# Performance work log

Measured on AMD Instinct MI355X. Metric: run time of the kernel, lower is better.

Reference implementation:

```python
"""Bidirectional hybrid encoder trunk: DEPTH layers, each a single pre-RMSNorm mixer sub-layer with
parallel head groups (Hymba-style) plus a Gemma-3n style per-layer input embedding.

One combined input projection D_MODEL -> IN_WIDTH is partitioned among three head groups that all read
the same normalised residual stream:
  A: chunked spatial-gating MLP (gMLP SGU, 4 heads x 128 ch, full 128x128 position mixing per chunk)
  B: short gated convolution (LFM2 style, 4 channel groups x 128, centred depthwise width-3 conv)
  C: multi-head latent attention (DeepSeek style, 8 heads, kv latent rank 512, decoupled shared rotary key,
     per-head QK RMS norm, dense bidirectional softmax swept over 128-query blocks)
Each branch has its own SiLU gate path (Mamba-block widening); gated branch outputs are RMS-normalised per
group, concatenated (A|B|C = MIX width) and mapped back by one output projection.

Inputs:  x (BATCH, SEQ, D_MODEL) f32, p (DEPTH, BATCH, SEQ, 256) f32, positions (BATCH, SEQ) int32,
         per-layer parameters stacked on a leading DEPTH axis.
Output:  (BATCH, SEQ, D_MODEL) residual stream after DEPTH layers.
"""
import jax, jax.numpy as jnp
from jax import lax
import numpy as np

D_MODEL = 2048
BATCH = 2
SEQ = 8192
DEPTH = 4

PLE_DIM = 256
EPS = 1e-6
MIX = D_MODEL

CHUNK = 128
A_HEAD = 128
A_WIDTH = MIX // 4
A_HEADS = A_WIDTH // A_HEAD

B_WIDTH = MIX // 4
CONV_W = 3

C_WIDTH = MIX - A_WIDTH - B_WIDTH
C_V = 128
C_HEADS = C_WIDTH // C_V
C_NOPE = 128
C_ROPE = 64
KV_RANK = 512
ROPE_BASE = 10000.0
Q_BLOCK = 128

IN_SPLITS = (A_WIDTH, A_WIDTH, A_WIDTH,
             B_WIDTH, B_WIDTH, B_WIDTH, B_WIDTH,
             C_HEADS * (C_NOPE + C_ROPE), KV_RANK, C_ROPE, C_WIDTH)
IN_WIDTH = 3 * A_WIDTH + 4 * B_WIDTH + C_HEADS * (C_NOPE + C_ROPE) + KV_RANK + C_ROPE + C_WIDTH


def rms_norm(x, g):
    x32 = x.astype(jnp.float32)
    y = x32 * lax.rsqrt(jnp.mean(x32 * x32, axis=-1, keepdims=True) + EPS)
    return y.astype(x.dtype) * g


def rope_tables(positions):
    inv = 1.0 / (ROPE_BASE ** (jnp.arange(0, C_ROPE, 2, dtype=jnp.float32) / C_ROPE))
    ang = positions.astype(jnp.float32)[..., None] * inv
    return jnp.cos(ang), jnp.sin(ang)


def apply_rope(x, cos, sin):
    half = x.shape[-1] // 2
    x1, x2 = x[..., :half], x[..., half:]
    out = jnp.concatenate([x1 * cos - x2 * sin, x2 * cos + x1 * sin], axis=-1)
    return out.astype(x.dtype)


def spatial_gating(u, v, z, v_gain, w_s, b_s):
    bsz, s_len, _ = u.shape
    v = rms_norm(v.reshape(bsz, s_len, A_HEADS, A_HEAD), v_gain)
    vc = v.reshape(bsz, s_len // CHUNK, CHUNK, A_HEADS, A_HEAD)
    s = jnp.einsum('hnm,bkmhc->bknhc', w_s, vc) + b_s.T[None, None, :, :, None]
    return u * s.reshape(bsz, s_len, A_WIDTH) * jax.nn.silu(z)


def short_conv(gate_b, gate_c, h, z, conv_w, conv_b):
    s_len = h.shape[1]
    pad = CONV_W // 2
    xp = jnp.pad(gate_c * h, ((0, 0), (pad, pad), (0, 0)))
    y = conv_b + sum(xp[:, j:j + s_len] * conv_w[j] for j in range(CONV_W))
    return gate_b * y * jax.nn.silu(z)


def latent_attention(q, c_kv, k_rope, z, cos, sin, kv_gain, w_ukv, qn_g, qr_g, kn_g, kr_g):
    bsz, s_len, _ = q.shape
    q = q.reshape(bsz, s_len, C_HEADS, C_NOPE + C_ROPE)
    q_nope = rms_norm(q[..., :C_NOPE], qn_g)
    q_rope = apply_rope(rms_norm(q[..., C_NOPE:], qr_g), cos[:, :, None], sin[:, :, None])
    kv = (rms_norm(c_kv, kv_gain) @ w_ukv).reshape(bsz, s_len, C_HEADS, C_NOPE + C_V)
    k_nope = rms_norm(kv[..., :C_NOPE], kn_g)
    v = kv[..., C_NOPE:]
    k_r = apply_rope(rms_norm(k_rope, kr_g), cos, sin)
    scale = (C_NOPE + C_ROPE) ** -0.5
    n_blk = s_len // Q_BLOCK

    def to_blocks(t):
        return jnp.moveaxis(t.reshape(bsz, n_blk, Q_BLOCK, *t.shape[2:]), 1, 0)

    def attend(blk):
        qn, qr = blk
        s = jnp.einsum('bqhd,bkhd->bhqk', qn, k_nope) + jnp.einsum('bqhr,bkr->bhqk', qr, k_r)
        w = jax.nn.softmax(s.astype(jnp.float32) * scale, axis=-1).astype(v.dtype)
        return jnp.einsum('bhqk,bkhd->bqhd', w, v)

    o = lax.map(attend, (to_blocks(q_nope), to_blocks(q_rope)))
    o = jnp.moveaxis(o, 0, 1).reshape(bsz, s_len, C_WIDTH)
    return o * jax.nn.silu(z)


def setup_inputs(seed: int = 0) -> dict:
    key = jax.random.key(seed)
    ks = jax.random.split(key, 24)
    f32 = jnp.float32

    def nrm(k, shape, scale):
        return jax.random.normal(k, shape, f32) * scale

    def gain(k, shape):
        return 1.0 + 0.01 * jax.random.normal(k, shape, f32)

    return {
        'x': jax.random.normal(ks[0], (BATCH, SEQ, D_MODEL), f32),
        'p': jax.random.normal(ks[1], (DEPTH, BATCH, SEQ, PLE_DIM), f32),
        'positions': jnp.broadcast_to(jnp.arange(SEQ, dtype=jnp.int32), (BATCH, SEQ)),
        'attn_norm': gain(ks[2], (DEPTH, D_MODEL)),
        'w_in': nrm(ks[3], (DEPTH, D_MODEL, IN_WIDTH), D_MODEL ** -0.5),
        'sgu_norm': gain(ks[4], (DEPTH, A_HEADS, A_HEAD)),
        'w_spatial': nrm(ks[5], (DEPTH, A_HEADS, CHUNK, CHUNK), CHUNK ** -0.5),
        'b_spatial': gain(ks[6], (DEPTH, A_HEADS, CHUNK)),
        'conv_w': nrm(ks[7], (DEPTH, CONV_W, B_WIDTH), CONV_W ** -0.5),
        'conv_b': nrm(ks[8], (DEPTH, B_WIDTH), 0.01),
        'kv_norm': gain(ks[9], (DEPTH, KV_RANK)),
        'w_ukv': nrm(ks[10], (DEPTH, KV_RANK, C_HEADS * (C_NOPE + C_V)), KV_RANK ** -0.5),
        'q_nope_norm': gain(ks[11], (DEPTH, C_NOPE)),
        'q_rope_norm': gain(ks[12], (DEPTH, C_ROPE)),
        'k_nope_norm': gain(ks[13], (DEPTH, C_NOPE)),
        'k_rope_norm': gain(ks[14], (DEPTH, C_ROPE)),
        'out_norm': gain(ks[15], (DEPTH, MIX)),
        'w_out': nrm(ks[16], (DEPTH, MIX, D_MODEL), MIX ** -0.5),
        'ple_norm': gain(ks[17], (DEPTH, D_MODEL)),
        'w_ple_gate': nrm(ks[18], (DEPTH, D_MODEL, D_MODEL), D_MODEL ** -0.5),
        'w_ple_proj': nrm(ks[19], (DEPTH, PLE_DIM, D_MODEL), PLE_DIM ** -0.5),
    }


def reference(x, p, positions, attn_norm, w_in, sgu_norm, w_spatial, b_spatial, conv_w, conv_b,
              kv_norm, w_ukv, q_nope_norm, q_rope_norm, k_nope_norm, k_rope_norm,
              out_norm, w_out, ple_norm, w_ple_gate, w_ple_proj):
    cos, sin = rope_tables(positions)
    split_pts = [int(c) for c in np.cumsum(IN_SPLITS)[:-1]]
    out_pts = [A_WIDTH, A_WIDTH + B_WIDTH]
    h = x
    for i in range(DEPTH):
        hn = rms_norm(h, attn_norm[i])
        proj = hn @ w_in[i]
        (a_u, a_v, a_z, b_b, b_c, b_h, b_z, c_q, c_kv, c_kr, c_z) = jnp.split(proj, split_pts, axis=-1)
        y_a = spatial_gating(a_u, a_v, a_z, sgu_norm[i], w_spatial[i], b_spatial[i])
        y_b = short_conv(b_b, b_c, b_h, b_z, conv_w[i], conv_b[i])
        y_c = latent_attention(c_q, c_kv, c_kr, c_z, cos, sin, kv_norm[i], w_ukv[i],
                               q_nope_norm[i], q_rope_norm[i], k_nope_norm[i], k_rope_norm[i])
        g_a, g_b, g_c = jnp.split(out_norm[i], out_pts)
        y = jnp.concatenate([rms_norm(y_a, g_a), rms_norm(y_b, g_b), rms_norm(y_c, g_c)], axis=-1)
        h = h + y @ w_out[i]
        gate = jax.nn.sigmoid(rms_norm(h, ple_norm[i]) @ w_ple_gate[i])
        h = h + gate * (p[i] @ w_ple_proj[i])
    return h
```

## Files before the change

### kernel.hip

```cpp
#include <hip/hip_runtime.h>
#include <hip/hip_cooperative_groups.h>
#include <cstdio>
#include <cstdint>
namespace cg = cooperative_groups;

constexpr int D_MODEL = 2048, BATCH = 2, SEQ = 8192, DEPTH = 4, T = BATCH * SEQ;
constexpr int PLE = 256, IN_W = 6720, LDP = 6912  ;
constexpr int OFF_AU = 0, OFF_AV = 512, OFF_AZ = 1024, OFF_BB = 1536, OFF_BC = 2048, OFF_BH = 2560, OFF_BZ = 3072,
              OFF_CQ = 3584, OFF_CKV = 5120, OFF_CKR = 5632, OFF_CZ = 5696;
constexpr float EPS = 1e-6f;
constexpr int NTHR = 512;
constexpr int YC = 0, YA = 1024, YB = 1536;

typedef unsigned short bf16_t;
typedef short bf16x8 __attribute__((ext_vector_type(8)));
typedef short s16x4 __attribute__((ext_vector_type(4)));
typedef float f32x4 __attribute__((ext_vector_type(4)));
typedef float f32x16 __attribute__((ext_vector_type(16)));
typedef unsigned u32x4 __attribute__((ext_vector_type(4)));
typedef unsigned u32x2 __attribute__((ext_vector_type(2)));

constexpr size_t SZ_WT_IN = (size_t)DEPTH * LDP * 2048 * 2, SZ_WT_UKV = (size_t)DEPTH * 2048 * 512 * 2, SZ_WT_SQ = (size_t)DEPTH * 2048 * 2048 * 2,
                 SZ_WT_PP = (size_t)DEPTH * 2048 * 256 * 2, SZ_PB = (size_t)DEPTH * T * 256 * 2, SZ_ACT = (size_t)T * 2048 * 2,
                 SZ_PROJ = (size_t)T * LDP * 2, SZ_CKVN = (size_t)T * 512 * 2, SZ_QK = (size_t)BATCH * 8 * SEQ * 192 * 2, SZ_ROPE = (size_t)T * 32 * 4;
constexpr size_t WS_WT_IN = 0, WS_WT_UKV = WS_WT_IN + SZ_WT_IN, WS_WT_OUT = WS_WT_UKV + SZ_WT_UKV, WS_WT_G = WS_WT_OUT + SZ_WT_SQ,
                 WS_WT_PP = WS_WT_G + SZ_WT_SQ, WS_PB = WS_WT_PP + SZ_WT_PP, WS_Y = WS_PB + SZ_PB  , WS_PROJ = WS_Y + SZ_ACT,
                 WS_PP = WS_PROJ + SZ_PROJ, WS_CKVN = WS_PP + SZ_ACT, WS_KV = WS_CKVN + SZ_CKVN, WS_Q = WS_KV + SZ_ACT, WS_K = WS_Q + SZ_QK,
                 WS_COS = WS_K + SZ_QK, WS_SIN = WS_COS + SZ_ROPE, WS_BAR = WS_SIN + SZ_ROPE, WS_SSQA = WS_BAR + 16384, WS_SSQC = WS_SSQA + (size_t)T * 4 * 4, WS_SSQ2 = WS_SSQC + (size_t)T * 8 * 4, WS_END = WS_SSQ2 + (size_t)T * 32 * 4;

struct Params {
    const float* x; const float* p; const int* positions; const float* attn_norm; const float* w_in; const float* sgu_norm; const float* w_spatial;
    const float* b_spatial; const float* conv_w; const float* conv_b; const float* kv_norm; const float* w_ukv; const float* q_nope_norm;
    const float* q_rope_norm; const float* k_nope_norm; const float* k_rope_norm; const float* out_norm; const float* w_out; const float* ple_norm;
    const float* w_ple_gate; const float* w_ple_proj; float* out; unsigned char* ws;
};

typedef const __attribute__((address_space(4))) Params* KPtr;
__device__ __forceinline__ KPtr kp_fresh() { KPtr k = (KPtr)__builtin_amdgcn_kernarg_segment_ptr(); asm volatile("" : "+s"(k)); return k; }
__device__ __forceinline__ int otid(int wv) { unsigned z = 0u; asm volatile("" : "+v"(z)); return (int)__builtin_amdgcn_mbcnt_hi(~0u, __builtin_amdgcn_mbcnt_lo(~0u, z)) + 64 * wv; }
__device__ __forceinline__ float bf2f(bf16_t u) { return __uint_as_float(((unsigned)u) << 16); }
__device__ __forceinline__ float bflo(unsigned w) { return __uint_as_float(w << 16); }
__device__ __forceinline__ float bfhi(unsigned w) { return __uint_as_float(w & 0xffff0000u); }
__device__ __forceinline__ unsigned cvt_pk_bf16(float lo, float hi) { unsigned r; asm volatile("v_cvt_pk_bf16_f32 %0, %1, %2" : "=v"(r) : "v"(lo), "v"(hi)); return r; }
__device__ __forceinline__ bf16_t f2bf(float f) { return (bf16_t)(cvt_pk_bf16(f, 0.f) & 0xffffu); }
__device__ __forceinline__ float wave_sum(float v) { v += __shfl_xor(v, 32); v += __shfl_xor(v, 16); v += __shfl_xor(v, 8); v += __shfl_xor(v, 4); v += __shfl_xor(v, 2); v += __shfl_xor(v, 1); return v; }
__device__ __forceinline__ float sum8(float v) { v += __shfl_xor(v, 4); v += __shfl_xor(v, 2); v += __shfl_xor(v, 1); return v; }
__device__ __forceinline__ float silu(float z) { return z / (1.f + __expf(-z)); }
__device__ __forceinline__ float sigmoidf(float z) { return 1.f / (1.f + __expf(-z)); }
__device__ __forceinline__ void unpack8(u32x4 w, float* f) { f[0] = bflo(w.x); f[1] = bfhi(w.x); f[2] = bflo(w.y); f[3] = bfhi(w.y); f[4] = bflo(w.z); f[5] = bfhi(w.z); f[6] = bflo(w.w); f[7] = bfhi(w.w); }
__device__ __forceinline__ u32x4 pack8(const float* f) { u32x4 w; w.x = cvt_pk_bf16(f[0], f[1]); w.y = cvt_pk_bf16(f[2], f[3]); w.z = cvt_pk_bf16(f[4], f[5]); w.w = cvt_pk_bf16(f[6], f[7]); return w; }

namespace pg8 {
#define PG8_LAS __attribute__((address_space(3)))
constexpr int BM = 256, BK = 64, HALF = 128, HTB = HALF * BK * 2, STAGE_BYTES = 8 * HTB, NXCD = 8, WGM = 8;
__host__ __device__ __forceinline__ int lds_byte(int r, int c) { const int st = (r >> 4) * 2 + (c >> 5), rr = r & 15, cc = c & 31, ob = rr * 64 + cc * 2; return st * 1024 + (ob ^ (((ob >> 9) & 1) << 5)); }
__host__ __device__ __forceinline__ void stage_rc(int b, int& R, int& C) { const int st = b / 1024, sb = b % 1024, swz = sb ^ (((sb >> 9) & 1) << 5); R = (st >> 1) * 16 + swz / 64; C = (st & 1) * 32 + (swz % 64) / 2; }
__host__ __device__ __forceinline__ int perm32(int rho) { const int n = rho >> 4, i = rho & 15; return 8 * (i >> 2) + 4 * n + (i & 3); }
struct Unit { int pm, pn; };
struct Gemm { const bf16_t* A; const bf16_t* Bt; int M, N, K; };
struct StaticOrder {
    int nM, nN, nwg, G, c;
    __device__ void init(int M, int N, int G_, int c_) { nM = M / BM; nN = N / BM; nwg = nM * nN; G = G_; c = c_; }
    __device__ bool next(int i, Unit& u) const {
        const long L = (long)i * G + c; if (L >= nwg) return false;
        int wgid = (int)L; { const int q = nwg / NXCD, r = nwg % NXCD, xcd = wgid % NXCD, off = wgid / NXCD; wgid = (xcd < r ? xcd * (q + 1) : r * (q + 1) + (xcd - r) * q) + off; }
        const int nig = WGM * nN, gid = wgid / nig, fm = gid * WGM, gsz = (nM - fm) < WGM ? (nM - fm) : WGM;
        u.pm = fm + ((wgid % nig) % gsz); u.pn = (wgid % nig) / gsz; return true;
    }
};
template <class Epi>
__device__ __forceinline__ void gemm_phase(PG8_LAS unsigned char* lds, const Gemm g, const StaticOrder& S, const Epi& E, int wv) {
    const int tid = otid(wv), wid = __builtin_amdgcn_readfirstlane(tid >> 6), lane = tid & 63, wr = wid >> 2, wc = wid & 3, fr = lane & 15, fq = lane >> 4;
    const int K = g.K, nt = K / BK;
    unsigned voffA[2], voffB[2];
#pragma unroll
    for (int i = 0; i < 2; ++i) { int R, C; stage_rc(tid * 16 + i * 8192, R, C); const int Rb = Epi::PERM ? ((R & ~31) + perm32(R & 31)) : R;
        voffA[i] = (unsigned)(R * K + C) * 2u; voffB[i] = (unsigned)(Rb * K + C) * 2u; }
    const size_t kstep = (size_t)(BK * 2);
    const size_t hstep = (size_t)HALF * K * 2;
    const size_t tstep = 2 * hstep;
    const unsigned ldsw = (unsigned)wid * 1024u;
// ... 68 lines not shown
#pragma unroll
            for (int b = 0; b < 2; ++b)
#pragma unroll
                for (int m = 0; m < 4; ++m)
#pragma unroll
                    for (int n = 0; n < 2; ++n) acc[a][b][m][n] = (f32x4){0.f, 0.f, 0.f, 0.f};
        cur = nxt; cA = nA; cB = nB; ++ui;
    }
    PG8_WAIT_V(0);
    if (wr == 0) PG8_BAR;
    PG8_BAR;
#undef PG8_SA
#undef PG8_SB
#undef PG8_STAGE
#undef PG8_LDA
#undef PG8_LDB
#undef PG8_MMA
#undef PG8_WAIT_V
#undef PG8_WAIT_L
#undef PG8_BAR
#undef PG8_SCHED
}

struct EpiBf16Store {
    static constexpr bool PERM = true; static constexpr bool HOOKS = false;
    bf16_t* O; int ldc;
    __device__ __forceinline__ void operator()(const f32x4 (&acc)[2][2][4][2], const Unit& u, int wr, int wc, int fr, int fq) const {
        const int row0 = u.pm * BM + wr * 64 + fr, col0 = u.pn * BM + wc * 32 + 8 * fq;
#pragma unroll
        for (int ai = 0; ai < 2; ++ai)
#pragma unroll
            for (int m = 0; m < 4; ++m) { bf16_t* rowp = O + (size_t)(row0 + ai * HALF + m * 16) * ldc + col0;
#pragma unroll
                for (int bj = 0; bj < 2; ++bj) { const f32x4 v0 = acc[ai][bj][m][0], v1 = acc[ai][bj][m][1];
                    u32x4 w; w.x = cvt_pk_bf16(v0[0], v0[1]); w.y = cvt_pk_bf16(v0[2], v0[3]); w.z = cvt_pk_bf16(v1[0], v1[1]); w.w = cvt_pk_bf16(v1[2], v1[3]);
                    *(u32x4*)(rowp + bj * HALF) = w; } }
    }
};
struct EpiResF32 {
    static constexpr bool PERM = false; static constexpr bool HOOKS = false;
    const float* in; float* out;
    __device__ __forceinline__ void operator()(const f32x4 (&acc)[2][2][4][2], const Unit& u, int wr, int wc, int fr, int fq) const {
        const int row0 = u.pm * BM + wr * 64 + fr, col0 = u.pn * BM + wc * 32 + 4 * fq;
#pragma unroll
        for (int ai = 0; ai < 2; ++ai)
#pragma unroll
            for (int m = 0; m < 4; ++m) { const size_t ro = (size_t)(row0 + ai * HALF + m * 16) * D_MODEL + col0;
#pragma unroll
                for (int bj = 0; bj < 2; ++bj)
#pragma unroll
                    for (int n = 0; n < 2; ++n) { const f32x4 r = *(const f32x4*)(in + ro + bj * HALF + n * 16); *(f32x4*)(out + ro + bj * HALF + n * 16) = r + acc[ai][bj][m][n]; } }
    }
};
struct EpiGate {
    static constexpr bool PERM = false; static constexpr bool HOOKS = false;
    float* h; const bf16_t* pp; const float* ssq_in;
    __device__ __forceinline__ void operator()(const f32x4 (&acc)[2][2][4][2], const Unit& u, int wr, int wc, int fr, int fq) const {
        int lx = fr | (fq << 4); asm volatile("" : "+v"(lx));
        const int frx = lx & 15, fqx = lx >> 4;
        const int row0 = u.pm * BM + wr * 64 + frx, col0 = u.pn * BM + wc * 32 + 4 * fqx;
#pragma unroll
        for (int ai = 0; ai < 2; ++ai) {
            float rs[4];
#pragma unroll
            for (int m = 0; m < 4; ++m) { const float* sp = ssq_in + ((row0 + ai * HALF + m * 16) * 32 + fqx * 8); const f32x4 a = *(const f32x4*)sp, b = *(const f32x4*)(sp + 4);
                float t = ((a[0] + a[1]) + (a[2] + a[3])) + ((b[0] + b[1]) + (b[2] + b[3])); t += __shfl_xor(t, 16); t += __shfl_xor(t, 32); rs[m] = rsqrtf(t * (1.f / 2048.f) + EPS); }
#pragma unroll
            for (int m = 0; m < 4; ++m) { const size_t ro = (size_t)(row0 + ai * HALF + m * 16) * D_MODEL + col0; const float rr = rs[m];
#pragma unroll
                for (int bj = 0; bj < 2; ++bj)
#pragma unroll
                    for (int n = 0; n < 2; ++n) { const size_t o = ro + bj * HALF + n * 16; const f32x4 r = *(const f32x4*)(h + o); const u32x2 pw = *(const u32x2*)(pp + o);
                        const f32x4 a = acc[ai][bj][m][n] * rr; f32x4 v;
                        v[0] = r[0] + sigmoidf(a[0]) * bflo(pw.x); v[1] = r[1] + sigmoidf(a[1]) * bfhi(pw.x); v[2] = r[2] + sigmoidf(a[2]) * bflo(pw.y); v[3] = r[3] + sigmoidf(a[3]) * bfhi(pw.y);
                        *(f32x4*)(h + o) = v; } } }
    }
};
struct EpiKV {
    static constexpr bool PERM = true; static constexpr bool HOOKS = false;
    bf16_t* Kb; bf16_t* KV; const float* kn_g; PG8_LAS float* xl;
    __device__ __forceinline__ void operator()(const f32x4 (&acc)[2][2][4][2], const Unit& u, int wr, int wc, int fr, int fq) const {
        const int rl0 = wr * 64 + fr, c0 = wc * 32 + 8 * fq, h = u.pn;
#pragma unroll
        for (int ai = 0; ai < 2; ++ai)
#pragma unroll
            for (int m = 0; m < 4; ++m) { const f32x4 a = acc[ai][0][m][0], b = acc[ai][0][m][1];
                float s = (a[0] * a[0] + a[1] * a[1]) + (a[2] * a[2] + a[3] * a[3]) + (b[0] * b[0] + b[1] * b[1]) + (b[2] * b[2] + b[3] * b[3]);
                s += __shfl_xor(s, 16); s += __shfl_xor(s, 32);
                if (fq == 0) xl[(ai * HALF + rl0 + m * 16) * 4 + wc] = s; }
        asm volatile("s_waitcnt lgkmcnt(0)" ::: "memory"); __builtin_amdgcn_s_barrier(); asm volatile("" ::: "memory");
        float g[8];
        { const f32x4 g0 = *(const f32x4*)(kn_g + c0), g1 = *(const f32x4*)(kn_g + c0 + 4);
#pragma unroll
          for (int j = 0; j < 4; ++j) { g[j] = g0[j]; g[4 + j] = g1[j]; } }
#pragma unroll
        for (int ai = 0; ai < 2; ++ai)
#pragma unroll
            for (int m = 0; m < 4; ++m) { const int rl = ai * HALF + rl0 + m * 16; const f32x4 p = *(const PG8_LAS f32x4*)(xl + rl * 4);
                const float rs = rsqrtf(((p[0] + p[1]) + (p[2] + p[3])) * (1.f / 128.f) + EPS);
                const int t = u.pm * BM + rl, b = t / SEQ, sq = t - b * SEQ;
                const f32x4 k0 = acc[ai][0][m][0] * rs, k1 = acc[ai][0][m][1] * rs, v0 = acc[ai][1][m][0], v1 = acc[ai][1][m][1];
                u32x4 w; w.x = cvt_pk_bf16(k0[0] * g[0], k0[1] * g[1]); w.y = cvt_pk_bf16(k0[2] * g[2], k0[3] * g[3]); w.z = cvt_pk_bf16(k1[0] * g[4], k1[1] * g[5]); w.w = cvt_pk_bf16(k1[2] * g[6], k1[3] * g[7]);
                *(u32x4*)(Kb + ((size_t)(b * 8 + h) * SEQ + sq) * 192 + c0) = w;
                u32x4 x; x.x = cvt_pk_bf16(v0[0], v0[1]); x.y = cvt_pk_bf16(v0[2], v0[3]); x.z = cvt_pk_bf16(v1[0], v1[1]); x.w = cvt_pk_bf16(v1[2], v1[3]);
                *(u32x4*)(KV + (size_t)t * 2048 + h * 256 + 128 + c0) = x; }
    }
};
struct EpiResMid {
    static constexpr bool PERM = false; static constexpr bool HOOKS = true; static constexpr int T1 = 16, T2 = 24;
    const float* in; float* out; const float* ssqa; const float* ssqc;
    bf16_t* hb; float* ssq2;
    __device__ __forceinline__ void hook1(f32x4 (&acc)[2][2][4][2], float (&hk)[8], const Unit& u, int wr, int fr) const {
        int frx = fr; asm volatile("" : "+v"(frx));
        const int row0 = u.pm * BM + wr * 64 + (frx & 15), fq = (frx >> 4) & 3;
        typedef float f32x2 __attribute__((ext_vector_type(2)));
#pragma unroll
        for (int ai = 0; ai < 2; ++ai) {
            float cs[4], as_[4];
#pragma unroll
            for (int m = 0; m < 4; ++m) { const int row = row0 + ai * HALF + m * 16; const f32x2 c = *(const f32x2*)(ssqc + (row * 8 + fq * 2)); cs[m] = c.x + c.y; as_[m] = ssqa[row * 4 + fq]; }
#pragma unroll
            for (int m = 0; m < 4; ++m) { cs[m] += __shfl_xor(cs[m], 16); cs[m] += __shfl_xor(cs[m], 32); as_[m] += __shfl_xor(as_[m], 16); as_[m] += __shfl_xor(as_[m], 32); }
#pragma unroll
            for (int m = 0; m < 4; ++m) {
                const float rsC = rsqrtf(cs[m] * (1.f / 1024.f) + EPS); const float sA = as_[m] * (1.f / 512.f) + EPS; const float rsA = rsqrtf(sA);
                hk[ai * 4 + m] = rsA; const float f = rsC * sA * rsA;
#pragma unroll
                for (int bj = 0; bj < 2; ++bj)
#pragma unroll
                    for (int n = 0; n < 2; ++n) acc[ai][bj][m][n] = acc[ai][bj][m][n] * f; }
            __builtin_amdgcn_sched_barrier(0);
        }
    }
    __device__ __forceinline__ void hook2(f32x4 (&acc)[2][2][4][2], const float (&hk)[8]) const {
#pragma unroll
        for (int ai = 0; ai < 2; ++ai)
#pragma unroll
            for (int m = 0; m < 4; ++m)
#pragma unroll
                for (int bj = 0; bj < 2; ++bj)
#pragma unroll
                    for (int n = 0; n < 2; ++n) acc[ai][bj][m][n] = acc[ai][bj][m][n] * hk[ai * 4 + m];
    }
    __device__ __forceinline__ void operator()(const f32x4 (&acc)[2][2][4][2], const Unit& u, int wr, int wc, int fr, int fq) const {
        const int row0 = u.pm * BM + wr * 64 + fr, col0 = u.pn * BM + wc * 32 + 4 * fq;
#pragma unroll
        for (int ai = 0; ai < 2; ++ai)
#pragma unroll
            for (int m = 0; m < 4; ++m) { const int row = row0 + ai * HALF + m * 16; const size_t ro = (size_t)row * D_MODEL + col0; float ss = 0.f;
#pragma unroll
                for (int bj = 0; bj < 2; ++bj)
#pragma unroll
                    for (int n = 0; n < 2; ++n) { const size_t o = ro + bj * HALF + n * 16; const f32x4 v = *(const f32x4*)(in + o) + acc[ai][bj][m][n]; *(f32x4*)(out + o) = v;
                        u32x2 w; w.x = cvt_pk_bf16(v[0], v[1]); w.y = cvt_pk_bf16(v[2], v[3]); *(u32x2*)(hb + o) = w; ss += (v[0] * v[0] + v[1] * v[1]) + (v[2] * v[2] + v[3] * v[3]); }
                ss += __shfl_xor(ss, 16); ss += __shfl_xor(ss, 32);
                if (fq == 0) ssq2[row * 32 + u.pn * 4 + wc] = ss; }
    }
};
}


#define XB_TMO      128
#define XB_XCNT(j)  (256  + 64 * (j))
#define XB_XSUB(j)  (1280 + 64 * (j))
#define XB_XGEN(j)  (2304 + 64 * (j))
#define XB_TOP      3328
#define XB_TOPGEN   3392
#define XCD_BAR_WORDS 3456
#define XB_SPIN_CAP (1u << 22)
__device__ __forceinline__ unsigned xb_ld(unsigned* p)              { return __hip_atomic_load(p, __ATOMIC_RELAXED, __HIP_MEMORY_SCOPE_AGENT); }
__device__ __forceinline__ unsigned xb_add(unsigned* p, unsigned v) { return __hip_atomic_fetch_add(p, v, __ATOMIC_RELAXED, __HIP_MEMORY_SCOPE_AGENT); }
__device__ __forceinline__ unsigned xb_xcc_id() { return (unsigned)__builtin_amdgcn_s_getreg((3 << 11) | 20) & 0xFu; }
#define XB_SPIN(cond, bar) do { unsigned _sp = 0; while (cond) { __builtin_amdgcn_s_sleep(1); \
    if ((++_sp & 255u) == 0u) { if (xb_ld(&(bar)[XB_TMO])) break; if (_sp > XB_SPIN_CAP) { atomicAdd(&(bar)[XB_TMO], 1u); break; } } } } while (0)
struct XcdBarrier { unsigned* bar; unsigned x; volatile PG8_LAS unsigned* st; };
__device__ __forceinline__ XcdBarrier xcd_barrier_post(unsigned* bar, volatile PG8_LAS unsigned* st, int wv) {
    XcdBarrier b; b.bar = bar; b.x = xb_xcc_id(); b.st = st;
    if (otid(wv) == 0) (void)xb_add(&bar[XB_XCNT(b.x)], 1u);
    return b;
}
__device__ __forceinline__ void xcd_barrier_complete(unsigned* bar, unsigned x, unsigned& nloc, unsigned& nx) {
    const unsigned G = gridDim.x * gridDim.y * gridDim.z;
    unsigned sum, cnt, mine, sp = 0u;
    for (;;) {
        sum = 0u; cnt = 0u; mine = 0u;
#pragma unroll
        for (unsigned j = 0; j < 16; ++j) { const unsigned c = xb_ld(&bar[XB_XCNT(j)]); sum += c; cnt += (c > 0u) ? 1u : 0u; mine = (j == x) ? c : mine; }
        if (sum == G) break;
        __builtin_amdgcn_s_sleep(1);
        if ((++sp & 255u) == 0u) { if (xb_ld(&bar[XB_TMO])) break; if (sp > XB_SPIN_CAP) { atomicAdd(&bar[XB_TMO], 1u); break; } }
    }
    nloc = mine > 0u ? mine : 1u; nx = cnt > 0u ? cnt : 1u;
}
__device__ __forceinline__ void xcd_barrier(const XcdBarrier& b, int wv) {
    asm volatile("s_waitcnt vmcnt(0)" ::: "memory");
    __syncthreads();
    if (otid(wv) == 0) {
        unsigned* bar = b.bar;
        __builtin_amdgcn_s_waitcnt(0);
        unsigned nloc = b.st[0], nx = b.st[1];
        if (nloc == 0u) { xcd_barrier_complete(bar, b.x, nloc, nx); b.st[0] = nloc; b.st[1] = nx; }
        const unsigned old = xb_add(&bar[XB_XSUB(b.x)], 1u);
        const unsigned gen = old / nloc;
        if (old + 1u == (gen + 1u) * nloc) {
            __builtin_amdgcn_fence(__ATOMIC_RELEASE, "agent");
            asm volatile("s_waitcnt vmcnt(0)" ::: "memory");
// ... 208 lines not shown
#undef RESC
}
}

struct TrJob { const float* W; const float* gain; bf16_t* Wt; int K, N, Npad, krot; };
__device__ __forceinline__ void tr_load(const TrJob& J, int tile, int tid, f32x4 (&v)[8]) {
    const int ntn = J.Npad / 128, tk = tile / ntn, tn = tile % ntn, k0 = tk * 128, n0 = tn * 128, c4 = (tid & 31) * 4, r0 = tid >> 5;
#pragma unroll
    for (int i = 0; i < 8; ++i) { const int k = k0 + r0 + i * 16; f32x4 x = (f32x4){0.f, 0.f, 0.f, 0.f};
        if (n0 + c4 < J.N) { x = *(const f32x4*)(J.W + (size_t)k * J.N + n0 + c4); if (J.gain) { const float g = J.gain[k]; x = x * g; } }
        v[i] = x; }
}
constexpr int TR_IN = (2048 / 128) * (LDP / 128), TR_UKV = (512 / 128) * (2048 / 128), TR_SQ = (2048 / 128) * (2048 / 128), TR_PP = (256 / 128) * (2048 / 128);
constexpr int TR_E0 = DEPTH * TR_IN, TR_E1 = TR_E0 + DEPTH * TR_UKV, TR_E2 = TR_E1 + DEPTH * TR_SQ, TR_E3 = TR_E2 + DEPTH * TR_SQ, TR_E4 = TR_E3 + DEPTH * TR_PP;
__device__ __forceinline__ TrJob tr_decode(KPtr P, int g, int& tile) {
    unsigned char* ws = P->ws; TrJob J;
    if (g < TR_E0) { const int l = g / TR_IN; tile = g - l * TR_IN; J = TrJob{P->w_in + (size_t)l * 2048 * IN_W, P->attn_norm + l * 2048, (bf16_t*)(ws + WS_WT_IN) + (size_t)l * LDP * 2048, 2048, IN_W, LDP, 0}; }
    else if (g < TR_E1) { const int q = g - TR_E0, l = q / TR_UKV; tile = q - l * TR_UKV; J = TrJob{P->w_ukv + (size_t)l * 512 * 2048, P->kv_norm + l * 512, (bf16_t*)(ws + WS_WT_UKV) + (size_t)l * 2048 * 512, 512, 2048, 2048, 0}; }
    else if (g < TR_E2) { const int q = g - TR_E1, l = q / TR_SQ; tile = q - l * TR_SQ; J = TrJob{P->w_out + (size_t)l * 2048 * 2048, P->out_norm + l * 2048, (bf16_t*)(ws + WS_WT_OUT) + (size_t)l * 2048 * 2048, 2048, 2048, 2048, 1024}; }
    else if (g < TR_E3) { const int q = g - TR_E2, l = q / TR_SQ; tile = q - l * TR_SQ; J = TrJob{P->w_ple_gate + (size_t)l * 2048 * 2048, P->ple_norm + l * 2048, (bf16_t*)(ws + WS_WT_G) + (size_t)l * 2048 * 2048, 2048, 2048, 2048, 0}; }
    else { const int q = g - TR_E3, l = q / TR_PP; tile = q - l * TR_PP; J = TrJob{P->w_ple_proj + (size_t)l * 256 * 2048, nullptr, (bf16_t*)(ws + WS_WT_PP) + (size_t)l * 2048 * 256, 256, 2048, 2048, 0}; }
    return J;
}
__device__ __forceinline__ void transpose_flat(KPtr P, float* lds, int wv) {
    const int tid = otid(wv);
    int g = blockIdx.x; if (g >= TR_E4) return;
    int tile; TrJob J = tr_decode(P, g, tile);
    f32x4 v[8]; tr_load(J, tile, tid, v);
    for (;;) {
        const int c4 = (tid & 31) * 4, r0 = tid >> 5;
#pragma unroll
        for (int i = 0; i < 8; ++i) { float* d = lds + (r0 + i * 16) * 129 + c4; d[0] = v[i][0]; d[1] = v[i][1]; d[2] = v[i][2]; d[3] = v[i][3]; }
        __syncthreads();
        const TrJob Jc = J; const int cur = tile; g += gridDim.x; const bool more = g < TR_E4;
        if (more) { J = tr_decode(P, g, tile); tr_load(J, tile, tid, v); }
        const int ntn = Jc.Npad / 128, tk = cur / ntn, tn = cur % ntn, k0 = tk * 128, n0 = tn * 128;
#pragma unroll
        for (int j = 0; j < 4; ++j) { const int c = tid + j * 512, kc = c & 15, n = c >> 4; const float* sp = lds + (kc * 8) * 129 + n;
            u32x4 w; w.x = cvt_pk_bf16(sp[0], sp[129]); w.y = cvt_pk_bf16(sp[2 * 129], sp[3 * 129]); w.z = cvt_pk_bf16(sp[4 * 129], sp[5 * 129]); w.w = cvt_pk_bf16(sp[6 * 129], sp[7 * 129]);
            *(u32x4*)(Jc.Wt + (size_t)(n0 + n) * Jc.K + ((k0 + Jc.krot) % Jc.K) + kc * 8) = w; }
        __syncthreads();
        if (!more) break;
    }
}
__device__ void phase_prep(KPtr P, float* lds, int wv) {
    unsigned char* ws = P->ws;
    transpose_flat(P, lds, wv);
    { const size_t n4 = (size_t)DEPTH * T * PLE / 4; const f32x4* src = (const f32x4*)P->p; u32x2* dst = (u32x2*)(ws + WS_PB);
      for (size_t i = (size_t)blockIdx.x * NTHR + otid(wv); i < n4; i += (size_t)gridDim.x * NTHR) { const f32x4 v = src[i]; u32x2 w; w.x = cvt_pk_bf16(v[0], v[1]); w.y = cvt_pk_bf16(v[2], v[3]); dst[i] = w; } }
    { float* cs = (float*)(ws + WS_COS); float* sn = (float*)(ws + WS_SIN);
      for (int i = blockIdx.x * NTHR + otid(wv); i < T * 32; i += gridDim.x * NTHR) { const int t = i >> 5, f = i & 31;
          const double inv = exp(-(double)(2 * f) / 64.0 * 9.210340371976184); const double ang = (double)P->positions[t] * inv; cs[i] = (float)cos(ang); sn[i] = (float)sin(ang); } }
}
__device__ void phase_rownorm(const float* __restrict__ src, bf16_t* __restrict__ dst, int wv) {
    const int tid = otid(wv), wid = tid >> 6, lane = tid & 63, stride = gridDim.x * 8;
    int row = blockIdx.x * 8 + wid; f32x4 v[8], nv[8];
    if (row < T) { const f32x4* p = (const f32x4*)(src + (size_t)row * 2048);
#pragma unroll
        for (int j = 0; j < 8; ++j) v[j] = p[lane + 64 * j]; }
    for (; row < T; row += stride) {
        const int rn = row + stride; const bool more = rn < T;
        if (more) { const f32x4* p = (const f32x4*)(src + (size_t)rn * 2048);
#pragma unroll
            for (int j = 0; j < 8; ++j) nv[j] = p[lane + 64 * j]; }
        float ss = 0.f;
#pragma unroll
        for (int j = 0; j < 8; ++j) ss += v[j][0] * v[j][0] + v[j][1] * v[j][1] + v[j][2] * v[j][2] + v[j][3] * v[j][3];
        ss = wave_sum(ss); const float rs = rsqrtf(ss * (1.f / 2048.f) + EPS);
        u32x2* d = (u32x2*)(dst + (size_t)row * 2048);
#pragma unroll
        for (int j = 0; j < 8; ++j) { u32x2 w; w.x = cvt_pk_bf16(v[j][0] * rs, v[j][1] * rs); w.y = cvt_pk_bf16(v[j][2] * rs, v[j][3] * rs); d[lane + 64 * j] = w; }
        if (more) {
#pragma unroll
            for (int j = 0; j < 8; ++j) v[j] = nv[j]; }
    }
}
__device__ void phase_post_rows(KPtr P, int l, int wv) {
    unsigned char* ws = P->ws; const bf16_t* __restrict__ PROJ = (const bf16_t*)(ws + WS_PROJ); bf16_t* __restrict__ Q = (bf16_t*)(ws + WS_Q); bf16_t* __restrict__ Kb = (bf16_t*)(ws + WS_K);
    bf16_t* __restrict__ CK = (bf16_t*)(ws + WS_CKVN); bf16_t* __restrict__ Y = (bf16_t*)(ws + WS_Y); const float* __restrict__ COS = (const float*)(ws + WS_COS); const float* __restrict__ SIN = (const float*)(ws + WS_SIN);
    const int tid = otid(wv), wid = tid >> 6, lane = tid & 63, h = lane >> 3, sub = lane & 7, ch = lane * 8, fi = (sub & 3) * 8;
    float gqn[16], gqr[8], gkr[8], w0[8], w1[8], w2[8], cb[8];
    { const float* qn_g = P->q_nope_norm + l * 128 + sub * 16; const float* qr_g = P->q_rope_norm + l * 64 + sub * 8; const float* kr_g = P->k_rope_norm + l * 64 + sub * 8;
      const float* cw = P->conv_w + (size_t)l * 3 * 512 + ch; const float* cbias = P->conv_b + (size_t)l * 512 + ch;
#pragma unroll
      for (int e = 0; e < 16; ++e) gqn[e] = qn_g[e];
#pragma unroll
      for (int e = 0; e < 8; ++e) { gqr[e] = qr_g[e]; gkr[e] = kr_g[e]; w0[e] = cw[e]; w1[e] = cw[512 + e]; w2[e] = cw[1024 + e]; cb[e] = cbias[e]; } }
    for (int t = blockIdx.x * 8 + wid; t < T; t += gridDim.x * 8) {
        const int b = t / SEQ, s = t % SEQ; const bf16_t* pr = PROJ + (size_t)t * LDP;
        const size_t qo = ((size_t)(b * 8 + h) * SEQ + s) * 192;
        const bool hasm = s > 0, hasp = s < SEQ - 1; const u32x4 zero4 = {0u, 0u, 0u, 0u};
        const u32x4 lqn0 = *(const u32x4*)(pr + OFF_CQ + 192 * h + sub * 16), lqn1 = *(const u32x4*)(pr + OFF_CQ + 192 * h + sub * 16 + 8);
        const u32x4 lqr = *(const u32x4*)(pr + OFF_CQ + 192 * h + 128 + sub * 8), lkr = *(const u32x4*)(pr + OFF_CKR + sub * 8), lkv = *(const u32x4*)(pr + OFF_CKV + ch);
        const u32x4 lbb = *(const u32x4*)(pr + OFF_BB + ch), lc0 = *(const u32x4*)(pr + OFF_BC + ch), lh0 = *(const u32x4*)(pr + OFF_BH + ch), lzz = *(const u32x4*)(pr + OFF_BZ + ch);
        const u32x4 lcm = hasm ? *(const u32x4*)(pr - LDP + OFF_BC + ch) : zero4, lhm = hasm ? *(const u32x4*)(pr - LDP + OFF_BH + ch) : zero4;
        const u32x4 lcp = hasp ? *(const u32x4*)(pr + LDP + OFF_BC + ch) : zero4, lhp = hasp ? *(const u32x4*)(pr + LDP + OFF_BH + ch) : zero4;
        const f32x4 lc0s = *(const f32x4*)(COS + (size_t)t * 32 + fi), lc1s = *(const f32x4*)(COS + (size_t)t * 32 + fi + 4), ls0s = *(const f32x4*)(SIN + (size_t)t * 32 + fi), ls1s = *(const f32x4*)(SIN + (size_t)t * 32 + fi + 4);
        float cs[8], sn[8];
#pragma unroll
        for (int e = 0; e < 4; ++e) { cs[e] = lc0s[e]; cs[4 + e] = lc1s[e]; sn[e] = ls0s[e]; sn[4 + e] = ls1s[e]; }
        {
            float f[16]; unpack8(lqn0, f); unpack8(lqn1, f + 8);
            float ss = 0.f;
#pragma unroll
            for (int e = 0; e < 16; ++e) ss += f[e] * f[e];
            ss = sum8(ss); const float rs = rsqrtf(ss * (1.f / 128.f) + EPS);
// ... 73 lines not shown
        bf16x8 bw[4];
#pragma unroll
        for (int kk = 0; kk < 4; ++kk) { const f32x4 a = wa[kk], c = wc[kk];
            u32x4 w; w.x = cvt_pk_bf16(a[0], a[1]); w.y = cvt_pk_bf16(a[2], a[3]); w.z = cvt_pk_bf16(c[0], c[1]); w.w = cvt_pk_bf16(c[2], c[3]); bw[kk] = *reinterpret_cast<bf16x8*>(&w); }
        f32x4 acc[8];
#pragma unroll
        for (int ct = 0; ct < 8; ++ct) { acc[ct] = (f32x4){0.f, 0.f, 0.f, 0.f};
#pragma unroll
            for (int kk = 0; kk < 4; ++kk) { const char* ap = lds + (ct * 16 + fr) * VST + (kk * 32 + fq * 8) * 2;
                const u32x2 lo = *(const u32x2*)ap, hi2 = *(const u32x2*)(ap + 8); u32x4 w = {lo.x, lo.y, hi2.x, hi2.y};
                acc[ct] = __builtin_amdgcn_mfma_f32_16x16x32_bf16(*reinterpret_cast<bf16x8*>(&w), bw[kk], acc[ct], 0, 0, 0); } }
        float ssa = 0.f;
#pragma unroll
        for (int ct = 0; ct < 8; ++ct) {
            const float v0 = bflo(uw[ct].x) * (acc[ct][0] + bias) * silu(bflo(zw[ct].x)), v1 = bfhi(uw[ct].x) * (acc[ct][1] + bias) * silu(bfhi(zw[ct].x));
            const float v2 = bflo(uw[ct].y) * (acc[ct][2] + bias) * silu(bflo(zw[ct].y)), v3 = bfhi(uw[ct].y) * (acc[ct][3] + bias) * silu(bfhi(zw[ct].y));
            ssa += (v0 * v0 + v1 * v1) + (v2 * v2 + v3 * v3);
            u32x2 w; w.x = cvt_pk_bf16(v0, v1); w.y = cvt_pk_bf16(v2, v3); *(u32x2*)(Y + (size_t)t * 2048 + YA + h * 128 + ct * 16 + fq * 4) = w; }
        ssa += __shfl_xor(ssa, 16); ssa += __shfl_xor(ssa, 32);
        if (fq == 0) ((float*)(ws + WS_SSQA))[(size_t)t * 4 + h] = ssa;
        __syncthreads();
    }
}
__device__ void phase_attn(KPtr P, char* lds, int wv) {
    unsigned char* ws = P->ws; const bf16_t* Q = (const bf16_t*)(ws + WS_Q); const bf16_t* Kb = (const bf16_t*)(ws + WS_K); const bf16_t* KV = (const bf16_t*)(ws + WS_KV);
    const bf16_t* PROJ = (const bf16_t*)(ws + WS_PROJ); bf16_t* Y = (bf16_t*)(ws + WS_Y);
    for (int v = blockIdx.x; v < BATCH * 8 * (SEQ / 256); v += gridDim.x) {
        const int h = v & 7, qb = (v >> 3) & 31, b = v >> 8; const size_t tq = (size_t)b * SEQ + qb * 256;
        att::attn_body(Q + ((size_t)(b * 8 + h) * SEQ + qb * 256) * 192, Kb + (size_t)(b * 8 + h) * SEQ * 192, KV + (size_t)b * SEQ * 2048 + h * 256 + 128,
                       PROJ + tq * LDP + OFF_CZ + h * 128, Y + tq * 2048 + YC + h * 128, (float*)(ws + WS_SSQC) + tq * 8 + h, SEQ, lds, wv);
    }
}

constexpr int LDS_BYTES = pg8::STAGE_BYTES + 16 + 4096 + att::SHM_QPARK;
static_assert(att::QPARK_OFF == pg8::STAGE_BYTES + 16 + 4096 && LDS_BYTES <= 160 * 1024, "LDS map");
static_assert(att::SHM_ATTN <= pg8::STAGE_BYTES, "attention LDS");
__global__ void __launch_bounds__(NTHR, 2) fwd_megakernel(Params P_args) {
    extern __shared__ __attribute__((aligned(16))) unsigned char lds[];
    cg::grid_group grid = cg::this_grid();
    unsigned char* ws = kp_fresh()->ws; const int G = gridDim.x;
    bf16_t* HN = (bf16_t*)(ws + WS_Y); bf16_t* Y = (bf16_t*)(ws + WS_Y); bf16_t* PROJ = (bf16_t*)(ws + WS_PROJ); bf16_t* PPb = (bf16_t*)(ws + WS_PP);
    bf16_t* CK = (bf16_t*)(ws + WS_CKVN); bf16_t* KV = (bf16_t*)(ws + WS_KV); bf16_t* Kb = (bf16_t*)(ws + WS_K);
    PG8_LAS unsigned char* llds = (PG8_LAS unsigned char*)lds;
    volatile PG8_LAS unsigned* bst = (volatile PG8_LAS unsigned*)(llds + pg8::STAGE_BYTES);
    const int wv = __builtin_amdgcn_readfirstlane((int)threadIdx.x >> 6);
    { const int t0_ = otid(wv); if (t0_ < 4) bst[t0_] = 0u; }
    __syncthreads();
    XcdBarrier xb = xcd_barrier_post((unsigned*)(ws + WS_BAR), bst, wv);
#define GSYNC() xcd_barrier(xb, wv)

    phase_prep(kp_fresh(), (float*)lds, wv);
    grid.sync();
    for (int l = 0; l < DEPTH; ++l) {
        const float* hin = (l == 0) ? kp_fresh()->x : kp_fresh()->out;
        phase_rownorm(hin, HN, wv);
        GSYNC();
        { pg8::Gemm g{HN, (const bf16_t*)(ws + WS_WT_IN) + (size_t)l * LDP * 2048, T, LDP, 2048}; pg8::StaticOrder S; S.init(T, LDP, G, (int)blockIdx.x);
          pg8::EpiBf16Store E{PROJ, LDP}; pg8::gemm_phase(llds, g, S, E, wv); }
        GSYNC();
        phase_sgu(kp_fresh(), l, (char*)lds, wv);
        phase_post_rows(kp_fresh(), l, wv);
        GSYNC();
        { pg8::Gemm g{CK, (const bf16_t*)(ws + WS_WT_UKV) + (size_t)l * 2048 * 512, T, 2048, 512}; pg8::StaticOrder S; S.init(T, 2048, G, (int)blockIdx.x);
          pg8::EpiKV E{Kb, KV, kp_fresh()->k_nope_norm + l * 128, (PG8_LAS float*)(llds + pg8::STAGE_BYTES + 16)}; pg8::gemm_phase(llds, g, S, E, wv); }
        { pg8::Gemm g{(const bf16_t*)(ws + WS_PB) + (size_t)l * T * 256, (const bf16_t*)(ws + WS_WT_PP) + (size_t)l * 2048 * 256, T, 2048, 256}; pg8::StaticOrder S; S.init(T, 2048, G, (int)blockIdx.x);
          pg8::EpiBf16Store E{PPb, 2048}; pg8::gemm_phase(llds, g, S, E, wv); }
        GSYNC();
        phase_attn(kp_fresh(), (char*)lds, wv);
        GSYNC();
        { pg8::Gemm g{Y, (const bf16_t*)(ws + WS_WT_OUT) + (size_t)l * 2048 * 2048, T, 2048, 2048}; pg8::StaticOrder S; S.init(T, 2048, G, (int)blockIdx.x);
          pg8::EpiResMid E{hin, kp_fresh()->out, (const float*)(ws + WS_SSQA), (const float*)(ws + WS_SSQC), (bf16_t*)(ws + WS_KV), (float*)(ws + WS_SSQ2)};   pg8::gemm_phase(llds, g, S, E, wv); }
        GSYNC();
        { pg8::Gemm g{(const bf16_t*)(ws + WS_KV), (const bf16_t*)(ws + WS_WT_G) + (size_t)l * 2048 * 2048, T, 2048, 2048}; pg8::StaticOrder S; S.init(T, 2048, G, (int)blockIdx.x);
          pg8::EpiGate E{kp_fresh()->out, PPb, (const float*)(ws + WS_SSQ2)}; pg8::gemm_phase(llds, g, S, E, wv); }
        if (l + 1 < DEPTH) GSYNC();
    }
}

extern "C" void kernel_launch(void* const* d_in, const int* in_sizes, int n_in, void* d_out, int out_size, void* d_ws, size_t ws_size, hipStream_t stream) {
    static int grid_blocks = 0;
    if (grid_blocks == 0) {
        if (n_in != 21 || out_size != T * D_MODEL || ws_size < WS_END) { fprintf(stderr, "kernel_launch: unexpected shapes (n_in %d, out %d, ws %zu need %zu)\n", n_in, out_size, ws_size, (size_t)WS_END); grid_blocks = -1; return; }
        int dev = 0, cus = 0, per_cu = 0;
        hipGetDevice(&dev); hipDeviceGetAttribute(&cus, hipDeviceAttributeMultiprocessorCount, dev);
        if (hipFuncSetAttribute((const void*)fwd_megakernel, hipFuncAttributeMaxDynamicSharedMemorySize, LDS_BYTES) != hipSuccess) { fprintf(stderr, "kernel_launch: hipFuncSetAttribute failed\n"); grid_blocks = -1; return; }
        hipOccupancyMaxActiveBlocksPerMultiprocessor(&per_cu, (const void*)fwd_megakernel, NTHR, LDS_BYTES);
        if (per_cu < 1) { fprintf(stderr, "kernel_launch: occupancy query says %d blocks per CU\n", per_cu); per_cu = 1; }
        if (per_cu > 1) per_cu = 1;
        grid_blocks = cus * per_cu;
    }
    if (grid_blocks < 0) return;
    Params P{};
    P.x = (const float*)d_in[0]; P.p = (const float*)d_in[1]; P.positions = (const int*)d_in[2]; P.attn_norm = (const float*)d_in[3]; P.w_in = (const float*)d_in[4];
    P.sgu_norm = (const float*)d_in[5]; P.w_spatial = (const float*)d_in[6]; P.b_spatial = (const float*)d_in[7]; P.conv_w = (const float*)d_in[8]; P.conv_b = (const float*)d_in[9];
    P.kv_norm = (const float*)d_in[10]; P.w_ukv = (const float*)d_in[11]; P.q_nope_norm = (const float*)d_in[12]; P.q_rope_norm = (const float*)d_in[13];
    P.k_nope_norm = (const float*)d_in[14]; P.k_rope_norm = (const float*)d_in[15]; P.out_norm = (const float*)d_in[16]; P.w_out = (const float*)d_in[17];
    P.ple_norm = (const float*)d_in[18]; P.w_ple_gate = (const float*)d_in[19]; P.w_ple_proj = (const float*)d_in[20]; P.out = (float*)d_out; P.ws = (unsigned char*)d_ws;
    if (hipMemsetAsync((unsigned char*)d_ws + WS_BAR, 0, 16384, stream) != hipSuccess) { fprintf(stderr, "kernel_launch: memset failed\n"); return; }
    void* args[] = {&P};
    hipError_t e = hipLaunchCooperativeKernel((const void*)fwd_megakernel, dim3(grid_blocks), dim3(NTHR), args, LDS_BYTES, stream);
    if (e != hipSuccess) fprintf(stderr, "kernel_launch: cooperative launch failed: %s (grid %d)\n", hipGetErrorString(e), grid_blocks);
}
```

Baseline: 7.422 ms.

## Keep inter-layer residual stream in bf16 workspace instead of f32 output

The residual stream between layers is now stored as bf16 in a new workspace buffer rather than as f32 in the output tensor. The gate epilogue reads the bf16 mid-layer residual (already written for the gate GEMM input) instead of the f32 h, and it writes bf16 except on the last layer. The next layer's row norm and out-projection epilogue read this bf16 copy. This halves residual read/write traffic across several phases, at the cost of accumulating bf16 rounding in the residual across layers.

```diff
diff --git a/kernel.hip b/kernel.hip
--- a/kernel.hip
+++ b/kernel.hip
@@ -26,7 +26,7 @@
 constexpr size_t WS_WT_IN = 0, WS_WT_UKV = WS_WT_IN + SZ_WT_IN, WS_WT_OUT = WS_WT_UKV + SZ_WT_UKV, WS_WT_G = WS_WT_OUT + SZ_WT_SQ,
                  WS_WT_PP = WS_WT_G + SZ_WT_SQ, WS_PB = WS_WT_PP + SZ_WT_PP, WS_Y = WS_PB + SZ_PB  , WS_PROJ = WS_Y + SZ_ACT,
                  WS_PP = WS_PROJ + SZ_PROJ, WS_CKVN = WS_PP + SZ_ACT, WS_KV = WS_CKVN + SZ_CKVN, WS_Q = WS_KV + SZ_ACT, WS_K = WS_Q + SZ_QK,
-                 WS_COS = WS_K + SZ_QK, WS_SIN = WS_COS + SZ_ROPE, WS_BAR = WS_SIN + SZ_ROPE, WS_SSQA = WS_BAR + 16384, WS_SSQC = WS_SSQA + (size_t)T * 4 * 4, WS_SSQ2 = WS_SSQC + (size_t)T * 8 * 4, WS_END = WS_SSQ2 + (size_t)T * 32 * 4;
+                 WS_COS = WS_K + SZ_QK, WS_SIN = WS_COS + SZ_ROPE, WS_BAR = WS_SIN + SZ_ROPE, WS_SSQA = WS_BAR + 16384, WS_SSQC = WS_SSQA + (size_t)T * 4 * 4, WS_SSQ2 = WS_SSQC + (size_t)T * 8 * 4, WS_H2 = WS_SSQ2 + (size_t)T * 32 * 4, WS_END = WS_H2 + SZ_ACT;
 
 struct Params {
     const float* x; const float* p; const int* positions; const float* attn_norm; const float* w_in; const float* sgu_norm; const float* w_spatial;
@@ -201,9 +201,9 @@
                     for (int n = 0; n < 2; ++n) { const f32x4 r = *(const f32x4*)(in + ro + bj * HALF + n * 16); *(f32x4*)(out + ro + bj * HALF + n * 16) = r + acc[ai][bj][m][n]; } }
     }
 };
-struct EpiGate {
+template <bool LAST> struct EpiGate {
     static constexpr bool PERM = false; static constexpr bool HOOKS = false;
-    float* h; const bf16_t* pp; const float* ssq_in;
+    const bf16_t* h1; const bf16_t* pp; const float* ssq_in; void* out;
     __device__ __forceinline__ void operator()(const f32x4 (&acc)[2][2][4][2], const Unit& u, int wr, int wc, int fr, int fq) const {
         int lx = fr | (fq << 4); asm volatile("" : "+v"(lx));
         const int frx = lx & 15, fqx = lx >> 4;
@@ -219,10 +219,11 @@
 #pragma unroll
                 for (int bj = 0; bj < 2; ++bj)
 #pragma unroll
-                    for (int n = 0; n < 2; ++n) { const size_t o = ro + bj * HALF + n * 16; const f32x4 r = *(const f32x4*)(h + o); const u32x2 pw = *(const u32x2*)(pp + o);
+                    for (int n = 0; n < 2; ++n) { const size_t o = ro + bj * HALF + n * 16; const u32x2 hw = *(const u32x2*)(h1 + o); const u32x2 pw = *(const u32x2*)(pp + o);
                         const f32x4 a = acc[ai][bj][m][n] * rr; f32x4 v;
-                        v[0] = r[0] + sigmoidf(a[0]) * bflo(pw.x); v[1] = r[1] + sigmoidf(a[1]) * bfhi(pw.x); v[2] = r[2] + sigmoidf(a[2]) * bflo(pw.y); v[3] = r[3] + sigmoidf(a[3]) * bfhi(pw.y);
-                        *(f32x4*)(h + o) = v; } } }
+                        v[0] = bflo(hw.x) + sigmoidf(a[0]) * bflo(pw.x); v[1] = bfhi(hw.x) + sigmoidf(a[1]) * bfhi(pw.x); v[2] = bflo(hw.y) + sigmoidf(a[2]) * bflo(pw.y); v[3] = bfhi(hw.y) + sigmoidf(a[3]) * bfhi(pw.y);
+                        if constexpr (LAST) *(f32x4*)((float*)out + o) = v;
+                        else { u32x2 w; w.x = cvt_pk_bf16(v[0], v[1]); w.y = cvt_pk_bf16(v[2], v[3]); *(u32x2*)((bf16_t*)out + o) = w; } } } }
     }
 };
 struct EpiKV {
@@ -255,9 +256,9 @@
                 *(u32x4*)(KV + (size_t)t * 2048 + h * 256 + 128 + c0) = x; }
     }
 };
-struct EpiResMid {
+template <bool IN_BF16> struct EpiResMid {
     static constexpr bool PERM = false; static constexpr bool HOOKS = true; static constexpr int T1 = 16, T2 = 24;
-    const float* in; float* out; const float* ssqa; const float* ssqc;
+    const void* in; const float* ssqa; const float* ssqc;
     bf16_t* hb; float* ssq2;
     __device__ __forceinline__ void hook1(f32x4 (&acc)[2][2][4][2], float (&hk)[8], const Unit& u, int wr, int fr) const {
         int frx = fr; asm volatile("" : "+v"(frx));
@@ -300,7 +301,10 @@
 #pragma unroll
                 for (int bj = 0; bj < 2; ++bj)
 #pragma unroll
-                    for (int n = 0; n < 2; ++n) { const size_t o = ro + bj * HALF + n * 16; const f32x4 v = *(const f32x4*)(in + o) + acc[ai][bj][m][n]; *(f32x4*)(out + o) = v;
+                    for (int n = 0; n < 2; ++n) { const size_t o = ro + bj * HALF + n * 16; f32x4 r;
+                        if constexpr (IN_BF16) { const u32x2 w = *(const u32x2*)((const bf16_t*)in + o); r = (f32x4){bflo(w.x), bfhi(w.x), bflo(w.y), bfhi(w.y)}; }
+                        else r = *(const f32x4*)((const float*)in + o);
+                        const f32x4 v = r + acc[ai][bj][m][n];
                         u32x2 w; w.x = cvt_pk_bf16(v[0], v[1]); w.y = cvt_pk_bf16(v[2], v[3]); *(u32x2*)(hb + o) = w; ss += (v[0] * v[0] + v[1] * v[1]) + (v[2] * v[2] + v[3] * v[3]); }
                 ss += __shfl_xor(ss, 16); ss += __shfl_xor(ss, 32);
                 if (fq == 0) ssq2[row * 32 + u.pn * 4 + wc] = ss; }
@@ -615,6 +619,23 @@
       for (int i = blockIdx.x * NTHR + otid(wv); i < T * 32; i += gridDim.x * NTHR) { const int t = i >> 5, f = i & 31;
           const double inv = exp(-(double)(2 * f) / 64.0 * 9.210340371976184); const double ang = (double)P->positions[t] * inv; cs[i] = (float)cos(ang); sn[i] = (float)sin(ang); } }
 }
+__device__ void phase_rownorm_bf(const bf16_t* __restrict__ src, bf16_t* __restrict__ dst, int wv) {
+    const int tid = otid(wv), wid = tid >> 6, lane = tid & 63, stride = gridDim.x * 8;
+    for (int row = blockIdx.x * 8 + wid; row < T; row += stride) {
+        const u32x4* p = (const u32x4*)(src + (size_t)row * 2048); float f[4][8]; float ss = 0.f;
+#pragma unroll
+        for (int j = 0; j < 4; ++j) { unpack8(p[lane + 64 * j], f[j]);
+#pragma unroll
+            for (int e = 0; e < 8; ++e) ss += f[j][e] * f[j][e]; }
+        ss = wave_sum(ss); const float rs = rsqrtf(ss * (1.f / 2048.f) + EPS);
+        u32x4* d = (u32x4*)(dst + (size_t)row * 2048);
+#pragma unroll
+        for (int j = 0; j < 4; ++j) {
+#pragma unroll
+            for (int e = 0; e < 8; ++e) f[j][e] *= rs;
+            d[lane + 64 * j] = pack8(f[j]); }
+    }
+}
 __device__ void phase_rownorm(const float* __restrict__ src, bf16_t* __restrict__ dst, int wv) {
     const int tid = otid(wv), wid = tid >> 6, lane = tid & 63, stride = gridDim.x * 8;
     int row = blockIdx.x * 8 + wid; f32x4 v[8], nv[8];
@@ -794,8 +815,8 @@
     phase_prep(kp_fresh(), (float*)lds, wv);
     grid.sync();
     for (int l = 0; l < DEPTH; ++l) {
-        const float* hin = (l == 0) ? kp_fresh()->x : kp_fresh()->out;
-        phase_rownorm(hin, HN, wv);
+        bf16_t* H2 = (bf16_t*)(ws + WS_H2);
+        if (l == 0) phase_rownorm(kp_fresh()->x, HN, wv); else phase_rownorm_bf(H2, HN, wv);
         GSYNC();
         { pg8::Gemm g{HN, (const bf16_t*)(ws + WS_WT_IN) + (size_t)l * LDP * 2048, T, LDP, 2048}; pg8::StaticOrder S; S.init(T, LDP, G, (int)blockIdx.x);
           pg8::EpiBf16Store E{PROJ, LDP}; pg8::gemm_phase(llds, g, S, E, wv); }
@@ -811,10 +832,12 @@
         phase_attn(kp_fresh(), (char*)lds, wv);
         GSYNC();
         { pg8::Gemm g{Y, (const bf16_t*)(ws + WS_WT_OUT) + (size_t)l * 2048 * 2048, T, 2048, 2048}; pg8::StaticOrder S; S.init(T, 2048, G, (int)blockIdx.x);
-          pg8::EpiResMid E{hin, kp_fresh()->out, (const float*)(ws + WS_SSQA), (const float*)(ws + WS_SSQC), (bf16_t*)(ws + WS_KV), (float*)(ws + WS_SSQ2)};   pg8::gemm_phase(llds, g, S, E, wv); }
+          if (l == 0) { pg8::EpiResMid<false> E{kp_fresh()->x, (const float*)(ws + WS_SSQA), (const float*)(ws + WS_SSQC), (bf16_t*)(ws + WS_KV), (float*)(ws + WS_SSQ2)}; pg8::gemm_phase(llds, g, S, E, wv); }
+          else { pg8::EpiResMid<true> E{H2, (const float*)(ws + WS_SSQA), (const float*)(ws + WS_SSQC), (bf16_t*)(ws + WS_KV), (float*)(ws + WS_SSQ2)}; pg8::gemm_phase(llds, g, S, E, wv); } }
         GSYNC();
         { pg8::Gemm g{(const bf16_t*)(ws + WS_KV), (const bf16_t*)(ws + WS_WT_G) + (size_t)l * 2048 * 2048, T, 2048, 2048}; pg8::StaticOrder S; S.init(T, 2048, G, (int)blockIdx.x);
-          pg8::EpiGate E{kp_fresh()->out, PPb, (const float*)(ws + WS_SSQ2)}; pg8::gemm_phase(llds, g, S, E, wv); }
+          if (l + 1 < DEPTH) { pg8::EpiGate<false> E{(const bf16_t*)(ws + WS_KV), PPb, (const float*)(ws + WS_SSQ2), H2}; pg8::gemm_phase(llds, g, S, E, wv); }
+          else { pg8::EpiGate<true> E{(const bf16_t*)(ws + WS_KV), PPb, (const float*)(ws + WS_SSQ2), kp_fresh()->out}; pg8::gemm_phase(llds, g, S, E, wv); } }
         if (l + 1 < DEPTH) GSYNC();
     }
 }
```

Result: faster. 7.249 ms (-2.3%).
